# Kernel tuning notes

Measured on AMD Instinct MI355X. Metric: run time of the kernel, lower is better.

Reference implementation:

```python
import jax, jax.numpy as jnp
from jax import lax

D_MODEL = 1024
BATCH = 8
SEQ = 2048
DEPTH = 2

CTX_LEN = 256
GRID_W = 64
N_MOD = 9
D_FF = 2816
EPS = 1e-6
A_HEADS = 4
A_HEAD_DIM = 128
A_WIDTH = A_HEADS * A_HEAD_DIM
MLSTM_CHUNK = 128
CONV_W = 3
B_GROUPS = 4
B_GROUP_DIM = 128
B_WIDTH = B_GROUPS * B_GROUP_DIM
SGU_CHUNK = 128
EVEN_IN = 4 * A_WIDTH + 4 * A_HEADS + 2 * B_WIDTH
EVEN_MIX = A_WIDTH + B_WIDTH
C_HEADS = 16
C_KV_HEADS = 4
C_GROUP = C_HEADS // C_KV_HEADS
C_HEAD_DIM = 64
WINDOW = 128
ATTN_BLOCK = 128
ODD_QKV = (C_HEADS + 2 * C_KV_HEADS) * C_HEAD_DIM
ROPE_BASE = 10000.0
N_EVEN = (DEPTH + 1) // 2
N_ODD = DEPTH // 2


f32 = jnp.float32


def _rms_norm(t):
    tf = t.astype(f32)
    return (tf * lax.rsqrt(jnp.mean(tf * tf, axis=-1, keepdims=True) + EPS)).astype(t.dtype)


def _modulation(s, w, b):
    m = s @ w + b
    return m.reshape(s.shape[0], N_MOD, 1, D_MODEL)


def _modulate(h, shift, scale):
    return _rms_norm(h) * (1.0 + scale) + shift


def _swiglu(h, w_in, w_out):
    g, u = jnp.split(h @ w_in, 2, axis=-1)
    return (jax.nn.silu(g) * u) @ w_out


def _axial_rope_tables(T):
    rows = T // GRID_W
    row, col = jnp.meshgrid(jnp.arange(rows), jnp.arange(GRID_W), indexing='ij')
    n_freq = C_HEAD_DIM // 4
    inv = ROPE_BASE ** (-jnp.arange(n_freq, dtype=f32) / n_freq)
    ang = jnp.concatenate([row.reshape(-1, 1).astype(f32) * inv,
                           col.reshape(-1, 1).astype(f32) * inv], axis=-1)
    return jnp.cos(ang), jnp.sin(ang)


def _apply_rope(t, cos, sin):
    x1, x2 = t[..., 0::2], t[..., 1::2]
    cs = cos[None, :, None, :].astype(t.dtype)
    sn = sin[None, :, None, :].astype(t.dtype)
    return jnp.stack([x1 * cs - x2 * sn, x1 * sn + x2 * cs], axis=-1).reshape(t.shape)


def _centred_depthwise_conv(x, w):
    C = x.shape[-1]
    return lax.conv_general_dilated(x, w[:, None, :].astype(x.dtype), window_strides=(1,),
                                    padding=[(CONV_W // 2, CONV_W // 2)],
                                    dimension_numbers=('NWC', 'WIO', 'NWC'),
                                    feature_group_count=C)


def _zero_state(B_):
    return (jnp.zeros((B_, A_HEADS, A_HEAD_DIM, A_HEAD_DIM), f32),
            jnp.zeros((B_, A_HEADS, A_HEAD_DIM), f32),
            jnp.zeros((B_, A_HEADS), f32))


def _mlstm_chunkwise(q, k, v, ig, lf, state):
    B_, H, T, d = q.shape
    L = MLSTM_CHUNK
    N = T // L
    q = q.reshape(B_, H, N, L, d)
    k = k.reshape(B_, H, N, L, d)
    v = v.reshape(B_, H, N, L, d)
    ig = ig.reshape(B_, H, N, L)
    b = jnp.cumsum(lf.reshape(B_, H, N, L), axis=-1)
    g = b[..., -1]
    a = g[..., None] - b + ig
    m_loc = jnp.max(a, axis=-1)
    w = jnp.exp(a - m_loc[..., None])
    C_loc = jnp.einsum('bhnl,bhnld,bhnle->bhnde', w, k, v)
    n_loc = jnp.einsum('bhnl,bhnld->bhnd', w, k)

    def step(carry, xs):
        C, n, m = carry
        g_j, m_loc_j, C_loc_j, n_loc_j = xs
        m_new = jnp.maximum(g_j + m, m_loc_j)
        dec = jnp.exp(g_j + m - m_new)
        add = jnp.exp(m_loc_j - m_new)
        C_new = dec[..., None, None] * C + add[..., None, None] * C_loc_j
        n_new = dec[..., None] * n + add[..., None] * n_loc_j
        return (C_new, n_new, m_new), (C, n, m)

    xs = (jnp.moveaxis(g, 2, 0), jnp.moveaxis(m_loc, 2, 0),
          jnp.moveaxis(C_loc, 2, 0), jnp.moveaxis(n_loc, 2, 0))
    final, (C_prev, n_prev, m_prev) = lax.scan(step, state, xs)
    C_prev = jnp.moveaxis(C_prev, 0, 2)
    n_prev = jnp.moveaxis(n_prev, 0, 2)
    m_prev = jnp.moveaxis(m_prev, 0, 2)

    e = b + m_prev[..., None]
    tril = jnp.tril(jnp.ones((L, L), dtype=bool))
    Dm = jnp.where(tril, b[..., :, None] - b[..., None, :] + ig[..., None, :], -jnp.inf)
    m_t = jnp.maximum(e, jnp.max(Dm, axis=-1))
    S = jnp.einsum('bhntd,bhnsd->bhnts', q, k) * jnp.exp(Dm - m_t[..., None])
    inter = jnp.exp(e - m_t)
    num = (jnp.einsum('bhnts,bhnse->bhnte', S, v)
           + inter[..., None] * jnp.einsum('bhntd,bhnde->bhnte', q, C_prev))
    den = jnp.sum(S, axis=-1) + inter * jnp.einsum('bhntd,bhnd->bhnt', q, n_prev)
    h = num / jnp.maximum(jnp.abs(den), jnp.exp(-m_t))[..., None]
    return h.reshape(B_, H, T, d), final


def _flip(ts):
    return tuple(jnp.flip(t, axis=2) for t in ts)


def _even_stream_inputs(n, w_in, conv_w, gate_b):
    B_, T, _ = n.shape
    p = n @ w_in
    qk, v, o, gates, uv = jnp.split(
        p, [2 * A_WIDTH, 3 * A_WIDTH, 4 * A_WIDTH, 4 * A_WIDTH + 4 * A_HEADS], axis=-1)
    q, k = jnp.split(jax.nn.silu(_centred_depthwise_conv(qk, conv_w)), 2, axis=-1)

    def heads(t):
        return t.reshape(B_, T, A_HEADS, A_HEAD_DIM).transpose(0, 2, 1, 3).astype(f32)

    q, k, v = heads(q), heads(k) * (A_HEAD_DIM ** -0.5), heads(v)
    gt = (gates.astype(f32) + gate_b.reshape(-1).astype(f32)).reshape(B_, T, 4, A_HEADS).transpose(2, 0, 3, 1)
    fwd = (gt[0], jax.nn.log_sigmoid(gt[1]))
    bwd = (gt[2], jax.nn.log_sigmoid(gt[3]))
    return (q, k, v), fwd, bwd, o, uv


def _spatial_gating(uv, norm_g, ws, sb):
    u, v = jnp.split(jax.nn.gelu(uv), 2, axis=-1)
    v = _rms_norm(v) * norm_g
    B_, T, _ = v.shape
    vb = v.reshape(B_, T // SGU_CHUNK, SGU_CHUNK, B_GROUPS, B_GROUP_DIM)
    mixed = jnp.einsum('gpq,bnqgc->bnpgc', ws, vb) + sb.T[:, :, None]
    return u * mixed.reshape(B_, T, B_WIDTH)


def _even_output(hsum, o, uv, mnorm, sgu_g, ws, sb, w_out):
    B_, H, T, d = hsum.shape
    hn = hsum * lax.rsqrt(jnp.mean(hsum * hsum, axis=-1, keepdims=True) + EPS) * mnorm[None, :, None, :].astype(f32)
    h_a = jax.nn.sigmoid(o) * hn.transpose(0, 2, 1, 3).reshape(B_, T, A_WIDTH).astype(o.dtype)
    h_b = _spatial_gating(uv, sgu_g, ws, sb)
    return jnp.concatenate([h_a, h_b], axis=-1) @ w_out


def _even_mixer(nx, nc, w_in, w_out, conv_w, gate_b, mnorm, sgu_g, ws, sb, need_ctx):
    qkv_c, fw_c, bw_c, o_c, uv_c = _even_stream_inputs(nc, w_in, conv_w, gate_b)
    qkv_x, fw_x, bw_x, o_x, uv_x = _even_stream_inputs(nx, w_in, conv_w, gate_b)
    zero = _zero_state(nx.shape[0])
    hc_f, st_f = _mlstm_chunkwise(*qkv_c, *fw_c, zero)
    hc_b, st_b = _mlstm_chunkwise(*_flip(qkv_c), *_flip(bw_c), zero)
    hx_f, _ = _mlstm_chunkwise(*qkv_x, *fw_x, st_f)
    hx_b, _ = _mlstm_chunkwise(*_flip(qkv_x), *_flip(bw_x), st_b)
    yx = _even_output(hx_f + jnp.flip(hx_b, axis=2), o_x, uv_x, mnorm, sgu_g, ws, sb, w_out)
    yc = None
    if need_ctx:
        yc = _even_output(hc_f + jnp.flip(hc_b, axis=2), o_c, uv_c, mnorm, sgu_g, ws, sb, w_out)
    return yx, yc


def _softmax_with_sink(sink, *scores):
    ref = scores[0]
    s0 = jnp.broadcast_to(sink[None, :, :, None, None].astype(f32), ref.shape[:-1] + (1,))
    p = jax.nn.softmax(jnp.concatenate([s0] + [s.astype(f32) for s in scores], axis=-1), axis=-1)
    parts = []
    off = 1
    for s in scores:
        parts.append(p[..., off:off + s.shape[-1]])
        off += s.shape[-1]
    return parts


def _window_attention(q, k, v, kc, vc, sink):
    B_, T, _, _ = q.shape
    nb = T // ATTN_BLOCK
    scale = C_HEAD_DIM ** -0.5
    qb = (q * scale).reshape(B_, nb, ATTN_BLOCK, C_KV_HEADS, C_GROUP, C_HEAD_DIM).transpose(1, 0, 2, 3, 4, 5)
    pad = ((0, 0), (ATTN_BLOCK, ATTN_BLOCK), (0, 0), (0, 0))
    kp, vp = jnp.pad(k, pad), jnp.pad(v, pad)
    offs = jnp.arange(ATTN_BLOCK)
    band_offs = jnp.arange(3 * ATTN_BLOCK) - ATTN_BLOCK

    def block(args):
        qj, j = args
        start = j * ATTN_BLOCK
        kj = lax.dynamic_slice_in_dim(kp, start, 3 * ATTN_BLOCK, axis=1)
        vj = lax.dynamic_slice_in_dim(vp, start, 3 * ATTN_BLOCK, axis=1)
        qpos = start + offs
        kpos = start + band_offs
        valid = (jnp.abs(qpos[:, None] - kpos[None, :]) <= WINDOW) & (kpos[None, :] >= 0) & (kpos[None, :] < T)
        s_band = jnp.where(valid, jnp.einsum('bqhgd,bkhd->bhgqk', qj, kj).astype(f32), -jnp.inf)
        s_ctx = jnp.einsum('bqhgd,bkhd->bhgqk', qj, kc)
        p_ctx, p_band = _softmax_with_sink(sink, s_ctx, s_band)
        return (jnp.einsum('bhgqk,bkhd->bqhgd', p_ctx.astype(vc.dtype), vc)
                + jnp.einsum('bhgqk,bkhd->bqhgd', p_band.astype(vj.dtype), vj))

    out = lax.map(block, (qb, jnp.arange(nb)))
    return out.transpose(1, 0, 2, 3, 4, 5).reshape(B_, T, C_HEADS * C_HEAD_DIM)


def _context_attention(qc, kc, vc, sink):
    B_, Tc = qc.shape[:2]
    q = (qc * (C_HEAD_DIM ** -0.5)).reshape(B_, Tc, C_KV_HEADS, C_GROUP, C_HEAD_DIM)
    (p,) = _softmax_with_sink(sink, jnp.einsum('bqhgd,bkhd->bhgqk', q, kc))
    return jnp.einsum('bhgqk,bkhd->bqhgd', p.astype(vc.dtype), vc).reshape(B_, Tc, C_HEADS * C_HEAD_DIM)


def _odd_mixer(nx, nc, w_qkv, w_out, sink, cos, sin, need_ctx):
    B_, T, _ = nx.shape
    Tc = nc.shape[1]
    qdim = C_HEADS * C_HEAD_DIM
    kvdim = C_KV_HEADS * C_HEAD_DIM
    q, k, v = jnp.split(nx @ w_qkv, [qdim, qdim + kvdim], axis=-1)
    q = _apply_rope(q.reshape(B_, T, C_HEADS, C_HEAD_DIM), cos, sin)
    k = _apply_rope(k.reshape(B_, T, C_KV_HEADS, C_HEAD_DIM), cos, sin)
    v = v.reshape(B_, T, C_KV_HEADS, C_HEAD_DIM)
    kc, vc = jnp.split(nc @ w_qkv[:, qdim:], 2, axis=-1)
    kc = kc.reshape(B_, Tc, C_KV_HEADS, C_HEAD_DIM)
    vc = vc.reshape(B_, Tc, C_KV_HEADS, C_HEAD_DIM)
    sink = sink.reshape(C_KV_HEADS, C_GROUP)
    yx = _window_attention(q, k, v, kc, vc, sink) @ w_out
    yc = None
    if need_ctx:
        qc = (nc @ w_qkv[:, :qdim]).reshape(B_, Tc, C_HEADS, C_HEAD_DIM)
        yc = _context_attention(qc, kc, vc, sink) @ w_out
    return yx, yc


def setup_inputs(seed: int = 0) -> dict:
    key = jax.random.key(seed)
    ks = jax.random.split(key, 20)
    D = D_MODEL

    def nrm(k, shape, scale):
        return jax.random.normal(k, shape, jnp.float32) * scale
# ... rest of the reference not shown
```

## Files before the change

### kernel.hip

```cpp
#include <hip/hip_runtime.h>
#include <hip/hip_cooperative_groups.h>
#include <cstdio>
#include <cstdint>
namespace cg = cooperative_groups;
namespace pg8 {
#define PG8_LAS __attribute__((address_space(3)))
typedef unsigned short bf16_t;
typedef short bf16x8 __attribute__((ext_vector_type(8)));
typedef float f32x4 __attribute__((ext_vector_type(4)));
typedef unsigned u32x4 __attribute__((ext_vector_type(4)));
constexpr int BM = 256, BK = 64, HALF = 128, HTB = HALF * BK * 2  , STAGE_BYTES = 8 * HTB, NXCD = 8, WGM = 8;

__host__ __device__ __forceinline__ int lds_byte(int r, int c) { const int st = (r >> 4) * 2 + (c >> 5), rr = r & 15, cc = c & 31, ob = rr * 64 + cc * 2; return st * 1024 + (ob ^ (((ob >> 9) & 1) << 5)); }
__host__ __device__ __forceinline__ void stage_rc(int b, int& R, int& C) { const int st = b / 1024, sb = b % 1024, swz = sb ^ (((sb >> 9) & 1) << 5); R = (st >> 1) * 16 + swz / 64; C = (st & 1) * 32 + (swz % 64) / 2; }
__host__ __device__ __forceinline__ int perm32(int rho) { const int n = rho >> 4, i = rho & 15; return 8 * (i >> 2) + 4 * n + (i & 3); }

struct Unit { int pm, pn, k0, nt; };
struct Gemm { const bf16_t* A; const bf16_t* Bt; int M, N, K; };

struct StaticOrder {
    int nM, nN, nwg, G, c, ntf;
    __host__ __device__ void init(int M, int N, int G_, int c_, int K_) { nM = M / BM; nN = N / BM; nwg = nM * nN; G = G_; c = c_; ntf = K_ / BK; }
    __host__ __device__ __forceinline__ bool next(int i, Unit& u) const {
        const long L = (long)i * G + c; if (L >= nwg) return false;
// ... 262 lines not shown
                    for (int m = 0; m < 4; ++m) {
                        const size_t off = (size_t)(row0 + ai * HALF + m * 16) * D + col0 + bj * HALF + n * 16;
                        const f32x4 pv = gv * acc[ai][bj][m][n];
                        if (split) {
                            *(f32x4*)(pc + off - (size_t)MX * D) = pv;
                        } else {
                            const f32x4 b = *(const f32x4*)(base + off);
                            *(f32x4*)(outp + off) = b + pv;
                        }
                        if (m & 1) asm volatile("" ::: "memory");
                    }
            }
    }
};
struct EpiPlain {
    static constexpr bool PERM = true, AFTER_DRAIN = false;
    bf16_t* O; int ldc;
    __device__ __forceinline__ void operator()(const f32x4 (&acc)[2][2][4][2], const Unit& u, int wr, int wc, int fr, int fq) const {
        const int row0 = u.pm * BM + wr * 64 + fr, col0 = u.pn * BM + wc * 32 + 8 * fq;
#pragma unroll
        for (int ai = 0; ai < 2; ++ai)
#pragma unroll
            for (int m = 0; m < 4; ++m) {
                bf16_t* rowp = O + (size_t)(row0 + ai * HALF + m * 16) * ldc + col0;
#pragma unroll
                for (int bj = 0; bj < 2; ++bj) {
                    const f32x4 v0 = acc[ai][bj][m][0], v1 = acc[ai][bj][m][1];
                    u32x4 w; w.x = ::pk2(v0[0], v0[1]); w.y = ::pk2(v0[2], v0[3]); w.z = ::pk2(v1[0], v1[1]); w.w = ::pk2(v1[2], v1[3]);
                    *(u32x4*)(rowp + bj * HALF) = w;
                }
            }
    }
};
struct EpiQKV {
    static constexpr bool PERM = true, AFTER_DRAIN = false;
    bf16_t* O; const float* rope;
    __device__ __forceinline__ void operator()(const f32x4 (&acc)[2][2][4][2], const Unit& u, int wr, int wc, int fr, int fq) const {
        const int row0 = u.pm * BM + wr * 64 + fr;
        const bool isx = u.pm < 64;
#pragma unroll
        for (int bj = 0; bj < 2; ++bj) {
            const int col0 = u.pn * BM + bj * HALF + wc * 32 + 8 * fq;
            const bool dorope = isx && (col0 < 1280);
            const float qs = (col0 < 1024) ? 0.125f : 1.f;
            const int p0 = (col0 & 63) >> 1;
            const int f0 = p0 & 15;
#pragma unroll
            for (int ai = 0; ai < 2; ++ai)
#pragma unroll
                for (int m = 0; m < 4; ++m) {
                    const int row = row0 + ai * HALF + m * 16;
                    f32x4 v0 = acc[ai][bj][m][0] * qs, v1 = acc[ai][bj][m][1] * qs;
                    if (dorope) {
                        const int t = row & 2047;
                        const int pos = (p0 < 16) ? (t >> 6) : (t & 63);
                        const f32x4 cs0 = *(const f32x4*)(rope + (pos * 16 + f0) * 2), cs1 = *(const f32x4*)(rope + (pos * 16 + f0) * 2 + 4);
                        f32x4 r0, r1;
                        r0[0] = v0[0] * cs0[0] - v0[1] * cs0[1]; r0[1] = v0[0] * cs0[1] + v0[1] * cs0[0];
                        r0[2] = v0[2] * cs0[2] - v0[3] * cs0[3]; r0[3] = v0[2] * cs0[3] + v0[3] * cs0[2];
                        r1[0] = v1[0] * cs1[0] - v1[1] * cs1[1]; r1[1] = v1[0] * cs1[1] + v1[1] * cs1[0];
                        r1[2] = v1[2] * cs1[2] - v1[3] * cs1[3]; r1[3] = v1[2] * cs1[3] + v1[3] * cs1[2];
                        v0 = r0; v1 = r1;
                    }
                    u32x4 w; w.x = ::pk2(v0[0], v0[1]); w.y = ::pk2(v0[2], v0[3]); w.z = ::pk2(v1[0], v1[1]); w.w = ::pk2(v1[2], v1[3]);
                    *(u32x4*)(O + (size_t)row * NQKV + col0) = w;
                }
        }
    }
};
}

__device__ __forceinline__ void tr_item(const float* W, int ldw, int k0, int srccol0, bf16_t* WT, int K, int destrow0, LAS float* scr, int lane) {
#pragma unroll 8
    for (int i = 0; i < 32; ++i) { const int kk = 2 * i + (lane >> 5); scr[kk * 33 + (lane & 31)] = W[(size_t)(k0 + kk) * ldw + srccol0 + (lane & 31)]; }
    asm volatile("s_waitcnt lgkmcnt(0)" ::: "memory");
    const int c = lane & 7;
#pragma unroll
    for (int j = 0; j < 4; ++j) { const int n = (lane >> 3) + 8 * j; const LAS float* s = scr + (8 * c) * 33 + n;
        u32x4 o; o.x = pk2(s[0 * 33], s[1 * 33]); o.y = pk2(s[2 * 33], s[3 * 33]); o.z = pk2(s[4 * 33], s[5 * 33]); o.w = pk2(s[6 * 33], s[7 * 33]);
        *(u32x4*)(WT + (size_t)(destrow0 + n) * K + k0 + 8 * c) = o; }
    asm volatile("s_waitcnt lgkmcnt(0)" ::: "memory");
}

__device__ __forceinline__ void p0_phase(LAS unsigned char* lds) {
    int tid_ = threadIdx.x; asm volatile("" : "+v"(tid_)); const int tid = tid_, lane = tid & 63, wid = __builtin_amdgcn_readfirstlane(tid >> 6), G = gridDim.x;
    unsigned char* ws = KA(ws);
    {
        LAS float* s = (LAS float*)lds;
        LAS float* red = (LAS float*)(lds + 36864);
        for (int i = tid; i < 9 * 1024; i += NTHREADS) { const float v = (i < 8192) ? KA(c)[i] : KA(c_ctx)[i - 8192]; s[i] = v / (1.f + expf(-v)); }
        __syncthreads();
        float* mod = (float*)(ws + WS_MOD);
        for (int tile = blockIdx.x; tile < 288; tile += G) {
            const int l = tile / 144, cg = tile % 144, n = cg * 64 + lane, kg = wid;
            float acc[9];
#pragma unroll
            for (int bi = 0; bi < 9; ++bi) acc[bi] = 0.f;
            const float* wp = KA(ada_w) + ((size_t)l * 1024 + kg * 128) * 9216 + n;
#pragma unroll 4
            for (int kk = 0; kk < 128; ++kk) {
                const float w = wp[(size_t)kk * 9216];
#pragma unroll
                for (int bi = 0; bi < 9; ++bi) acc[bi] += s[bi * 1024 + kg * 128 + kk] * w;
            }
#pragma unroll
            for (int bi = 0; bi < 9; ++bi) red[(kg * 9 + bi) * 64 + lane] = acc[bi];
            __syncthreads();
            for (int i = tid; i < 576; i += NTHREADS) {
                const int bi = i >> 6, cc = i & 63; float sum = 0.f;
#pragma unroll
                for (int k2 = 0; k2 < 8; ++k2) sum += red[(k2 * 9 + bi) * 64 + cc];
                mod[((size_t)l * 9 + bi) * 9216 + cg * 64 + cc] = sum + KA(ada_b)[l * 9216 + cg * 64 + cc];
            }
            __syncthreads();
        }
    }
    {
        const int gt = blockIdx.x * NTHREADS + tid, GT = G * NTHREADS;
        float* wg = (float*)(ws + WS_WG);
        for (int i = gt; i < 16 * 1024; i += GT) { const int g = i >> 10, k = i & 1023; wg[i] = KA(even_w_in)[(size_t)k * 3088 + 2048 + g]; }
        float* rope = (float*)(ws + WS_ROPE);
        for (int i = gt; i < 64 * 16; i += GT) { const int pos = i >> 4, f = i & 15; const float inv = powf(10000.f, -(float)f / 16.f); const float ang = (float)pos * inv; rope[2 * i] = cosf(ang); rope[2 * i + 1] = sinf(ang); }
    }
    {
        LAS float* scr = (LAS float*)(lds + wid * 16384);
        const int gw = blockIdx.x * 8 + wid, NGW = G * 8;
        constexpr int I_IN = 16 * 176, I_OUT = 44 * 32, I_EIN = 16 * 96, I_SQ = 16 * 32, I_QKV = 16 * 48;
        constexpr int NITEMS = 4 * I_IN + 4 * I_OUT + I_EIN + I_SQ + I_QKV + I_SQ;
        for (int it = gw; it < NITEMS; it += NGW) {
            int r = it;
            if (r < 4 * I_IN) { const int mi = r / I_IN; r -= mi * I_IN; const int kb = r / 176, nb = r % 176; const int n0 = nb * 32;
                const int dest = (n0 < 2816) ? ((n0 >> 7) * 256 + (n0 & 127)) : ((((n0 - 2816) >> 7) * 256) + 128 + ((n0 - 2816) & 127));
                tr_item(KA(ffn_w_in) + (size_t)mi * 1024 * 5632, 5632, kb * 64, n0, (bf16_t*)(ws + WS_WIN + mi * SZ_WIN), 1024, dest, scr, lane); continue; }
            r -= 4 * I_IN;
            if (r < 4 * I_OUT) { const int mi = r / I_OUT; r -= mi * I_OUT; const int kb = r / 32, nb = r % 32;
                tr_item(KA(ffn_w_out) + (size_t)mi * 2816 * 1024, 1024, kb * 64, nb * 32, (bf16_t*)(ws + WS_WOUT + mi * SZ_WOUT), 2816, nb * 32, scr, lane); continue; }
            r -= 4 * I_OUT;
            if (r < I_EIN) { const int kb = r / 96, nb = r % 96; const int src = nb < 64 ? nb * 32 : 2064 + (nb - 64) * 32;
                tr_item(KA(even_w_in), 3088, kb * 64, src, (bf16_t*)(ws + WS_WEIN), 1024, nb * 32, scr, lane); continue; }
            r -= I_EIN;
            if (r < I_SQ) { const int kb = r / 32, nb = r % 32; tr_item(KA(even_w_out), 1024, kb * 64, nb * 32, (bf16_t*)(ws + WS_WEOUT), 1024, nb * 32, scr, lane); continue; }
            r -= I_SQ;
            if (r < I_QKV) { const int kb = r / 48, nb = r % 48; tr_item(KA(odd_w_qkv), 1536, kb * 64, nb * 32, (bf16_t*)(ws + WS_WQKV), 1024, nb * 32, scr, lane); continue; }
            r -= I_QKV;
            { const int kb = r / 32, nb = r % 32; tr_item(KA(odd_w_out), 1024, kb * 64, nb * 32, (bf16_t*)(ws + WS_WOOUT), 1024, nb * 32, scr, lane); }
        }
    }
}

template <bool GATES>
__device__ __forceinline__ void norm_phase(LAS unsigned char* lds, const float* hx, const float* hc, bf16_t* A0, const float* modl, int shift_i, int scale_i, int nrows,
                                           const float* wg, const float* gate_b, float* gates, float* copy_c) {
    int tid_ = threadIdx.x; asm volatile("" : "+v"(tid_)); const int tid = tid_, lane = tid & 63, wid = __builtin_amdgcn_readfirstlane(tid >> 6), G = gridDim.x;
    LAS float* wgs = (LAS float*)lds;
    if (GATES) { for (int i = tid; i < 16 * 1024 / 4; i += NTHREADS) ((LAS f32x4*)wgs)[i] = ((const f32x4*)wg)[i]; __syncthreads(); }
    const int R0 = blockIdx.x * 8 + wid, RS = G * 8;
    f32x4 vn[4], pn[4];
#define NORM_LOAD(R_) do { const bool isx_ = (R_) < MX; const float* src_ = isx_ ? hx + (size_t)(R_) * D : hc + (size_t)((R_) - MX) * D; \
        _Pragma("unroll") for (int j = 0; j < 4; ++j) { vn[j] = *(const f32x4*)(src_ + 256 * j + 4 * lane); \
            pn[j] = (copy_c && !isx_) ? *(const f32x4*)(copy_c + (size_t)((R_) - MX) * D + 256 * j + 4 * lane) : (f32x4){0.f, 0.f, 0.f, 0.f}; } } while (0)
    if (R0 < nrows) NORM_LOAD(R0);
    for (int R = R0; R < nrows; R += RS) {
        const bool isx = R < MX;
        const int bi = isx ? (R >> 11) : 8;
        const float* mb = modl + (size_t)bi * 9216;
        f32x4 v[4]; float ss = 0.f;
#pragma unroll
        for (int j = 0; j < 4; ++j) { v[j] = vn[j] + pn[j];
            if (copy_c && !isx) *(f32x4*)((float*)hc + (size_t)(R - MX) * D + 256 * j + 4 * lane) = v[j];
            ss += (v[j][0] * v[j][0] + v[j][1] * v[j][1]) + (v[j][2] * v[j][2] + v[j][3] * v[j][3]); }
        if (R + RS < nrows) NORM_LOAD(R + RS);
        const float rstd = 1.0f / sqrtf(wave_sum(ss) * (1.f / D) + EPS);
#pragma unroll
        for (int j = 0; j < 4; ++j) {
            const f32x4 sc = *(const f32x4*)(mb + scale_i * 1024 + 256 * j + 4 * lane), sh = *(const f32x4*)(mb + shift_i * 1024 + 256 * j + 4 * lane);
            v[j] = v[j] * rstd * (sc + 1.f) + sh;
            u32x2 w; w.x = pk2(v[j][0], v[j][1]); w.y = pk2(v[j][2], v[j][3]);
            *(u32x2*)(A0 + (size_t)R * D + 256 * j + 4 * lane) = w;
        }
        if (GATES) {
            float mine = 0.f;
#pragma unroll 1
            for (int g = 0; g < 16; ++g) {
                float d = 0.f;
#pragma unroll
                for (int j = 0; j < 4; ++j) { const f32x4 w = *(const LAS f32x4*)(wgs + g * 1024 + 256 * j + 4 * lane); d += (v[j][0] * w[0] + v[j][1] * w[1]) + (v[j][2] * w[2] + v[j][3] * w[3]); }
                d = wave_sum(d);
                if (lane == g) mine = d;
            }
            if (lane < 16) gates[(size_t)R * 16 + lane] = mine + gate_b[lane];
        }
    }
    if (GATES) __syncthreads();
}

__device__ __forceinline__ void qkprep_phase(LAS unsigned char* lds, const bf16_t* P, const float* convw, bf16_t* Qc, bf16_t* Kc, bf16_t* KcT) {
    int tid_ = threadIdx.x; asm volatile("" : "+v"(tid_)); const int tid = tid_;
    constexpr int LD = 136;
    LAS bf16_t* Tt = (LAS bf16_t*)lds;
    LAS float* cw = (LAS float*)(lds + 34816);
    const int seg = tid & 15;
    for (int unit = blockIdx.x; unit < 576; unit += gridDim.x) {
        const int h = unit & 3, gc = unit >> 2, n = gc % 18, b = gc / 18;
        const int sbase = n < 2 ? MX + b * CTXL : b * SEQ, T = n < 2 ? CTXL : SEQ, t0 = n < 2 ? n * 128 : (n - 2) * 128;
        for (int i = tid; i < 768; i += NTHREADS) { const int qk = i / 384, j = (i % 384) >> 7, ch = i & 127; cw[i] = convw[j * 1024 + qk * 512 + h * 128 + ch]; }
        __syncthreads();
#pragma unroll 1
        for (int it = 0; it < 4; ++it) {
            const int l = (tid + NTHREADS * it) >> 4;
            const int tin = t0 + l;
            const size_t R = (size_t)(sbase + tin);
            const bf16_t* pr = P + R * NEV + h * 128 + seg * 8;
            const u32x4 z = (u32x4){0u, 0u, 0u, 0u};
#pragma unroll
            for (int qk = 0; qk < 2; ++qk) {
                const bf16_t* pp = pr + qk * 512;
                const u32x4 c0 = *(const u32x4*)pp; const u32x4 pv = tin > 0 ? *(const u32x4*)(pp - NEV) : z; const u32x4 nx = tin < T - 1 ? *(const u32x4*)(pp + NEV) : z;
                float y[8];
#pragma unroll
                for (int hf = 0; hf < 2; ++hf) {
                    const f32x4 w0 = *(const LAS f32x4*)(cw + (qk * 3 + 0) * 128 + seg * 8 + 4 * hf), w1 = *(const LAS f32x4*)(cw + (qk * 3 + 1) * 128 + seg * 8 + 4 * hf), w2v = *(const LAS f32x4*)(cw + (qk * 3 + 2) * 128 + seg * 8 + 4 * hf);
                    y[4 * hf + 0] = w0[0] * bflo(pv[2 * hf]) + w1[0] * bflo(c0[2 * hf]) + w2v[0] * bflo(nx[2 * hf]);
                    y[4 * hf + 1] = w0[1] * bfhi(pv[2 * hf]) + w1[1] * bfhi(c0[2 * hf]) + w2v[1] * bfhi(nx[2 * hf]);
                    y[4 * hf + 2] = w0[2] * bflo(pv[2 * hf + 1]) + w1[2] * bflo(c0[2 * hf + 1]) + w2v[2] * bflo(nx[2 * hf + 1]);
                    y[4 * hf + 3] = w0[3] * bfhi(pv[2 * hf + 1]) + w1[3] * bfhi(c0[2 * hf + 1]) + w2v[3] * bfhi(nx[2 * hf + 1]);
                }
                const float scl = qk ? 0.08838834764831845f : 1.f;
                u32x4 o;
#pragma unroll
                for (int w2 = 0; w2 < 4; ++w2) o[w2] = pk2(silu_f(y[2 * w2]) * scl, silu_f(y[2 * w2 + 1]) * scl);
// ... 243 lines not shown
                const size_t R = (size_t)(rbase + 16 * wid + r);
#pragma unroll
                for (int jb = 0; jb < 8; ++jb) {
                    f32x4 acc = (f32x4){0.f, 0.f, 0.f, 0.f};
#pragma unroll
                    for (int ks = 0; ks < 4; ++ks) acc = mfma16(ldsfrag(lds + OFF_V + (16 * jb + r) * LDB + (32 * ks + 8 * q) * 2), wf[ks], acc);
                    const u32x2 uu = *(const u32x2*)(P + R * NEV + 2048 + g * 128 + 16 * jb + 4 * q);
                    u32x2 w; w.x = pk2(gelu_tanh(bflo(uu.x)) * (acc[0] + sbp), gelu_tanh(bfhi(uu.x)) * (acc[1] + sbp)); w.y = pk2(gelu_tanh(bflo(uu.y)) * (acc[2] + sbp), gelu_tanh(bfhi(uu.y)) * (acc[3] + sbp));
                    *(u32x2*)(A1 + R * D + 512 + g * 128 + 16 * jb + 4 * q) = w;
                }
            }
            __syncthreads();
        }
    }
}

__device__ __forceinline__ void combine_phase(const bf16_t* Hdir, const bf16_t* P, const float* mnorm, bf16_t* A1) {
    int tid_ = threadIdx.x; asm volatile("" : "+v"(tid_)); const int tid = tid_, lane = tid & 63, wid = __builtin_amdgcn_readfirstlane(tid >> 6);
    for (int R = blockIdx.x * 8 + wid; R < MT; R += gridDim.x * 8) {
        const int col = lane * 8;
        const u32x4 h0 = *(const u32x4*)(Hdir + (size_t)R * 512 + col), h1 = *(const u32x4*)(Hdir + ((size_t)MT + R) * 512 + col);
        float a[8];
#pragma unroll
        for (int k = 0; k < 4; ++k) { a[2 * k] = bflo(h0[k]) + bflo(h1[k]); a[2 * k + 1] = bfhi(h0[k]) + bfhi(h1[k]); }
        float ss = 0.f;
#pragma unroll
        for (int k = 0; k < 8; ++k) ss += a[k] * a[k];
        ss = row16_sum(ss);
        const float rstd = 1.0f / sqrtf(ss * (1.f / 128.f) + EPS);
        const f32x4 m0 = *(const f32x4*)(mnorm + col), m1 = *(const f32x4*)(mnorm + col + 4);
        const u32x4 ov = *(const u32x4*)(P + (size_t)R * NEV + 1536 + col);
        u32x4 w;
        w.x = pk2(sigmoid_f(bflo(ov[0])) * a[0] * rstd * m0[0], sigmoid_f(bfhi(ov[0])) * a[1] * rstd * m0[1]);
        w.y = pk2(sigmoid_f(bflo(ov[1])) * a[2] * rstd * m0[2], sigmoid_f(bfhi(ov[1])) * a[3] * rstd * m0[3]);
        w.z = pk2(sigmoid_f(bflo(ov[2])) * a[4] * rstd * m1[0], sigmoid_f(bfhi(ov[2])) * a[5] * rstd * m1[1]);
        w.w = pk2(sigmoid_f(bflo(ov[3])) * a[6] * rstd * m1[2], sigmoid_f(bfhi(ov[3])) * a[7] * rstd * m1[3]);
        *(u32x4*)(A1 + (size_t)R * D + col) = w;
    }
}

__device__ __forceinline__ void attn_phase(LAS unsigned char* lds, const bf16_t* QKV, const float* sink, bf16_t* A1) {
    int tid_ = threadIdx.x; asm volatile("" : "+v"(tid_)); const int tid = tid_, lane = tid & 63, wid = __builtin_amdgcn_readfirstlane(tid >> 6), r = lane & 15, q = lane >> 4;
    constexpr int LK = 72, LKB = LK * 2, OFF_K = 0, OFF_V = 9216, OFF_P = 18432, PSZ = 64 * LKB;
    LAS bf16_t* Ks = (LAS bf16_t*)(lds + OFF_K); LAS bf16_t* Vt = (LAS bf16_t*)(lds + OFF_V);
    LAS bf16_t* Ps = (LAS bf16_t*)(lds + OFF_P + wid * PSZ);
    const LAS unsigned char* Pb = lds + OFF_P + wid * PSZ;
    for (int unit = blockIdx.x; unit < 512; unit += gridDim.x) {
        asm volatile("" : "+s"(QKV), "+s"(A1));
        const int hk = unit & 3, j = (unit >> 2) & 15, b = unit >> 6;
        const int g = wid >> 1, hq = hk * 4 + g, tok0 = (wid & 1) * 64;
        const int qrow0 = b * SEQ + j * 128 + tok0;
        bf16x8 qf[4][2];
#pragma unroll
        for (int mt = 0; mt < 4; ++mt)
#pragma unroll
            for (int ks = 0; ks < 2; ++ks) qf[mt][ks] = *(const bf16x8*)(QKV + (size_t)(qrow0 + 16 * mt + r) * NQKV + hq * 64 + 32 * ks + 8 * q);
        float mrun[4], lrun[4]; f32x4 oacc[4][4];
        const float sk = sink[hq];
#pragma unroll
        for (int mt = 0; mt < 4; ++mt) { mrun[mt] = sk; lrun[mt] = 1.f;
#pragma unroll
            for (int dt = 0; dt < 4; ++dt) oacc[dt][mt] = (f32x4){0.f, 0.f, 0.f, 0.f}; }
        const int tfirst = 0, tlast = (j == 15) ? 7 : 9;
        u32x4 kvn, vvn;
        const unsigned voffk = (unsigned)(((tid >> 3) * NQKV + (tid & 7) * 8) * 2);
#define ATTN_TILE_ROW(ti_) ((ti_) < 4 ? MX + b * CTXL + (ti_) * 64 : b * SEQ + (j - 1 + (((ti_) - 4) >> 1)) * 128 + (((ti_) - 4) & 1) * 64)
#define ATTN_LOAD(ti_) do { const char* kp_ = (const char*)(QKV + (size_t)ATTN_TILE_ROW(ti_) * NQKV + 1024 + hk * 64); kvn = *(const u32x4*)(kp_ + voffk); vvn = *(const u32x4*)(kp_ + 512 + voffk); } while (0)
        ATTN_LOAD(tfirst);
        for (int ti = tfirst; ti <= tlast; ++ti) {
            if (j == 0 && (ti == 4 || ti == 5)) continue;
            int kpos0; bool band;
            if (ti < 4) { kpos0 = 0; band = false; }
            else { const int kb = j - 1 + ((ti - 4) >> 1); kpos0 = kb * 128 + ((ti - 4) & 1) * 64; band = (kb != j); }
            __syncthreads();
            {
                const int key = tid >> 3, sg = tid & 7;
                *(LAS u32x4*)(Ks + key * LK + sg * 8) = kvn;
#pragma unroll
                for (int w2 = 0; w2 < 4; ++w2) { Vt[(sg * 8 + 2 * w2) * LK + key] = (bf16_t)(vvn[w2] & 0xffffu); Vt[(sg * 8 + 2 * w2 + 1) * LK + key] = (bf16_t)(vvn[w2] >> 16); }
            }
            { int tn = ti + 1; if (j == 0 && tn == 4) tn = 6; if (tn <= tlast) ATTN_LOAD(tn); }
            __syncthreads();
            {
                bf16x8 kf0[4];
#pragma unroll
                for (int nt = 0; nt < 4; ++nt) kf0[nt] = ldsfrag(lds + OFF_K + (16 * nt + r) * LKB + (8 * q) * 2);
#pragma unroll
                for (int mt = 0; mt < 4; ++mt) {
                    f32x4 s[4];
#pragma unroll
                    for (int nt = 0; nt < 4; ++nt) { f32x4 a = (f32x4){0.f, 0.f, 0.f, 0.f}; a = mfma16(kf0[nt], qf[mt][0], a); a = mfma16(ldsfrag(lds + OFF_K + (16 * nt + r) * LKB + (32 + 8 * q) * 2), qf[mt][1], a); s[nt] = a; }
                    if (band) {
                        const int qp = j * 128 + tok0 + 16 * mt + r;
#pragma unroll
                        for (int nt = 0; nt < 4; ++nt)
#pragma unroll
                            for (int i = 0; i < 4; ++i) { const int df = qp - (kpos0 + 16 * nt + 4 * q + i); if (df > 128 || df < -128) s[nt][i] = -1e30f; }
                    }
                    float mx = fmaxf(fmaxf(fmaxf(s[0][0], s[0][1]), fmaxf(s[0][2], s[0][3])), fmaxf(fmaxf(s[1][0], s[1][1]), fmaxf(s[1][2], s[1][3])));
                    mx = fmaxf(mx, fmaxf(fmaxf(fmaxf(s[2][0], s[2][1]), fmaxf(s[2][2], s[2][3])), fmaxf(fmaxf(s[3][0], s[3][1]), fmaxf(s[3][2], s[3][3]))));
                    mx = fmaxf(mx, __shfl_xor(mx, 16)); mx = fmaxf(mx, __shfl_xor(mx, 32));
                    const float mn = fmaxf(mrun[mt], mx), alpha = __expf(mrun[mt] - mn);
                    float rsum = 0.f;
#pragma unroll
                    for (int nt = 0; nt < 4; ++nt) {
                        const float p0 = __expf(s[nt][0] - mn), p1 = __expf(s[nt][1] - mn), p2 = __expf(s[nt][2] - mn), p3 = __expf(s[nt][3] - mn);
                        rsum += (p0 + p1) + (p2 + p3);
                        u32x2 w; w.x = pk2(p0, p1); w.y = pk2(p2, p3);
                        *(LAS u32x2*)(Ps + (16 * mt + r) * LK + 16 * nt + 4 * q) = w;
                    }
                    rsum += __shfl_xor(rsum, 16); rsum += __shfl_xor(rsum, 32);
                    lrun[mt] = lrun[mt] * alpha + rsum; mrun[mt] = mn;
#pragma unroll
                    for (int dt = 0; dt < 4; ++dt) oacc[dt][mt] *= alpha;
                    asm volatile("" ::: "memory");
                }
            }
#pragma unroll
            for (int mt = 0; mt < 4; ++mt) {
                const bf16x8 p0 = ldsfrag(Pb + (16 * mt + r) * LKB + (8 * q) * 2), p1 = ldsfrag(Pb + (16 * mt + r) * LKB + (32 + 8 * q) * 2);
#pragma unroll
                for (int dt = 0; dt < 4; ++dt) {
                    oacc[dt][mt] = mfma16(ldsfrag(lds + OFF_V + (16 * dt + r) * LKB + (8 * q) * 2), p0, oacc[dt][mt]);
                    oacc[dt][mt] = mfma16(ldsfrag(lds + OFF_V + (16 * dt + r) * LKB + (32 + 8 * q) * 2), p1, oacc[dt][mt]);
                }
                asm volatile("" ::: "memory");
            }
        }
#pragma unroll
        for (int mt = 0; mt < 4; ++mt) { const float inv = 1.f / lrun[mt]; const size_t R = (size_t)(qrow0 + 16 * mt + r);
#pragma unroll
            for (int dt = 0; dt < 4; ++dt) { const f32x4 o = oacc[dt][mt] * inv; u32x2 w; w.x = pk2(o[0], o[1]); w.y = pk2(o[2], o[3]);
                *(u32x2*)(A1 + R * D + hq * 64 + 16 * dt + 4 * q) = w; } }
    }
    __syncthreads();
}

__device__ __forceinline__ void final_phase(float* out, const float* fnorm) {
    int tid_ = threadIdx.x; asm volatile("" : "+v"(tid_)); const int tid = tid_, lane = tid & 63, wid = __builtin_amdgcn_readfirstlane(tid >> 6);
    for (int R = blockIdx.x * 8 + wid; R < MX; R += gridDim.x * 8) {
        float* src = out + (size_t)R * D;
        f32x4 v[4]; float ss = 0.f;
#pragma unroll
        for (int j = 0; j < 4; ++j) { v[j] = *(const f32x4*)(src + 256 * j + 4 * lane); ss += (v[j][0] * v[j][0] + v[j][1] * v[j][1]) + (v[j][2] * v[j][2] + v[j][3] * v[j][3]); }
        const float rstd = 1.0f / sqrtf(wave_sum(ss) * (1.f / D) + EPS);
#pragma unroll
        for (int j = 0; j < 4; ++j) { const f32x4 w = *(const f32x4*)(fnorm + 256 * j + 4 * lane); *(f32x4*)(src + 256 * j + 4 * lane) = v[j] * rstd * w; }
    }
}

#define GAS __attribute__((address_space(1)))
typedef GAS unsigned gu32;
#define RLX_AGENT __ATOMIC_RELAXED, __HIP_MEMORY_SCOPE_AGENT
#define XB_TMO      128
#define XB_XCNT(j)  (256  + 64 * (j))
#define XB_XSUB(j)  (1280 + 64 * (j))
#define XB_XGEN(j)  (2304 + 64 * (j))
#define XB_TOP      3328
#define XB_TOPGEN   3392
#define XCD_BAR_WORDS 3456
#define XB_SPIN_CAP (1u << 18)

__device__ __forceinline__ unsigned xb_ld(unsigned* p)              { return __hip_atomic_load(p, __ATOMIC_RELAXED, __HIP_MEMORY_SCOPE_AGENT); }
__device__ __forceinline__ unsigned xb_add(unsigned* p, unsigned v) { return __hip_atomic_fetch_add(p, v, __ATOMIC_RELAXED, __HIP_MEMORY_SCOPE_AGENT); }
__device__ __forceinline__ unsigned xb_xcc_id() { return (unsigned)__builtin_amdgcn_s_getreg((3 << 11) | 20) & 0xFu; }
#define XB_SPIN(cond, bar) do { unsigned _sp = 0; while (cond) { __builtin_amdgcn_s_sleep(1); \
    if ((++_sp & 255u) == 0u) { if (xb_ld(&(bar)[XB_TMO])) break; if (_sp > XB_SPIN_CAP) { atomicAdd(&(bar)[XB_TMO], 1u); break; } } } } while (0)

struct XcdBarrier {
    unsigned* bar; unsigned x;
    volatile LAS unsigned* st;
};

__device__ __forceinline__ XcdBarrier xcd_barrier_post(unsigned* bar, volatile LAS unsigned* st) {
// ... 65 lines not shown
#define EN_ALL 1
#endif
#ifndef EN_P0
#define EN_P0 EN_ALL
#endif
#ifndef EN_NORM
#define EN_NORM EN_ALL
#endif
#ifndef EN_GEMM
#define EN_GEMM (EN_ALL ? 15 : 0)
#endif
#ifndef EN_MLSTM
#define EN_MLSTM EN_ALL
#endif
#ifndef EN_SGU
#define EN_SGU EN_ALL
#endif
#ifndef EN_COMB
#define EN_COMB EN_ALL
#endif
#ifndef EN_ATTN
#define EN_ATTN EN_ALL
#endif
#ifndef EN_FINAL
#define EN_FINAL EN_ALL
#endif
__global__ void __launch_bounds__(NTHREADS, 2) fwd_kernel(Args a_unused) {
    extern __shared__ __attribute__((aligned(16))) unsigned char lds_raw[];
    LAS unsigned char* lds = (LAS unsigned char*)lds_raw;
    cg::grid_group grid = cg::this_grid();
    unsigned char* ws = KA(ws);
    const int G = gridDim.x, c = blockIdx.x;
    float* Hx = KA(out); float* Hc = (float*)(ws + WS_HC);
    bf16_t* A0 = (bf16_t*)(ws + WS_A0); bf16_t* A1 = (bf16_t*)(ws + WS_A1); bf16_t* BIG = (bf16_t*)(ws + WS_BIG);
    bf16_t* Hdir = (bf16_t*)(ws + WS_A0);
    const float* mod = (const float*)(ws + WS_MOD);
    float* gates = (float*)(ws + WS_GATES);
    const int lo = KA(ph_lo), hi = KA(ph_hi);
    volatile LAS unsigned* barst = (volatile LAS unsigned*)(lds + LDS_BYTES - 16);
    if (threadIdx.x < 2) barst[threadIdx.x] = 0u;
    __syncthreads();
    XcdBarrier bar = xcd_barrier_post((unsigned*)(ws + WS_CTL), barst);
    enum { K_P0, K_NORM, K_NORMG, K_SWIGLU, K_RESID, K_PLAIN, K_QKV, K_MIX0, K_COMB, K_ATTN, K_FINAL, K_PREP };
    for (int ph = lo; ph < hi; ++ph) {
        const int layer = ph >= 13 ? 1 : 0;
        const int lp = ph >= 13 ? ph - 13 : ph - 1;
        const float* modl = mod + (size_t)layer * 9 * 9216;
        int kind = K_P0, M = MT, gi = 0, ffn = 0, Kd = 1024; float coef = 1.f;
        const bf16_t* Aop = A0; const bf16_t* Wop = nullptr;
        const float* bxp = Hx; const float* bcp = Hc;
        if (ph == 0) kind = K_P0;
        else if (ph == 23) kind = K_FINAL;
        else if (lp == 0) { kind = K_NORM; gi = 0; if (layer == 0) { bxp = KA(x); bcp = KA(ctx); } }
        else if (lp == 1) { kind = K_SWIGLU; ffn = layer * 2; }
        else if (lp == 2) { kind = K_RESID; Aop = BIG; Wop = (const bf16_t*)(ws + WS_WOUT + (size_t)(layer * 2) * SZ_WOUT); Kd = 2816; gi = 2; coef = 0.5f; if (layer == 0) { bxp = KA(x); bcp = KA(ctx); } }
        else if (layer == 0) {
            if (lp == 3) { kind = K_NORMG; gi = 3; }
            else if (lp == 4) kind = K_PLAIN;
            else if (lp == 5) kind = K_PREP;
            else if (lp == 6) kind = K_MIX0;
            else if (lp == 7) kind = K_COMB;
            else if (lp == 8) { kind = K_RESID; Aop = A1; Wop = (const bf16_t*)(ws + WS_WEOUT); gi = 5; }
            else if (lp == 9) { kind = K_NORM; gi = 6; }
            else if (lp == 10) { kind = K_SWIGLU; ffn = 1; }
            else { kind = K_RESID; Aop = BIG; Wop = (const bf16_t*)(ws + WS_WOUT + SZ_WOUT); Kd = 2816; gi = 8; coef = 0.5f; }
        } else {
            if (lp == 3) { kind = K_NORM; gi = 3; }
            else if (lp == 4) kind = K_QKV;
            else if (lp == 5) kind = K_ATTN;
            else if (lp == 6) { kind = K_RESID; Aop = A1; Wop = (const bf16_t*)(ws + WS_WOOUT); gi = 5; M = MX; }
            else if (lp == 7) { kind = K_NORM; gi = 6; M = MX; }
            else if (lp == 8) { kind = K_SWIGLU; ffn = 3; M = MX; }
            else { kind = K_RESID; Aop = BIG; Wop = (const bf16_t*)(ws + WS_WOUT + 3 * SZ_WOUT); Kd = 2816; gi = 8; coef = 0.5f; M = MX; }
        }
        const int nrep = ((REP_MASK >> kind) & 1) ? 2 : 1;
        for (int rep = 0; rep < nrep; ++rep) {
        if (rep == 1) { if (kind == K_RESID) { bxp = Hx; bcp = Hc; coef = 0.f; } __syncthreads(); }
        if (kind == K_P0) { if (EN_P0) p0_phase(lds); }
        else if (kind == K_NORM) { if (EN_NORM) norm_phase<false>(lds, bxp, bcp, A0, modl, gi, gi + 1, M, nullptr, nullptr, nullptr, (ph > 1 && M == MT) ? (float*)(ws + WS_PC) : nullptr); }
        else if (kind == K_NORMG) { if (EN_NORM) norm_phase<true>(lds, Hx, Hc, A0, modl, gi, gi + 1, M, (const float*)(ws + WS_WG), KA(mlstm_gate_b), gates, (float*)(ws + WS_PC)); }
        else if (kind == K_SWIGLU) { if (EN_GEMM & 1) { pg8::Gemm g{A0, (const bf16_t*)(ws + WS_WIN + (size_t)ffn * SZ_WIN), M, 5632, 1024}; pg8::StaticOrder S; S.init(M, 5632, G, c, 1024); pg8::EpiSwiglu E{BIG};
            pg8::gemm_phase<pg8::EpiSwiglu, pg8::StaticOrder, true, true>(lds, g, S, E); } }
        else if (kind == K_RESID) { if (EN_GEMM & 2) { pg8::Gemm g{Aop, Wop, M, 1024, Kd}; pg8::SplitCtxOrder S; S.init(1024, G, c, Kd, M == MT ? 64 : 0); pg8::EpiResid E{bxp, bcp, Hx, Hc, (float*)(ws + WS_PC), modl + gi * 1024, coef};
            pg8::gemm_phase<pg8::EpiResid, pg8::SplitCtxOrder, true, true>(lds, g, S, E); } }
        else if (kind == K_PLAIN) { if (EN_GEMM & 4) { pg8::Gemm g{A0, (const bf16_t*)(ws + WS_WEIN), MT, NEV, 1024}; pg8::StaticOrder S; S.init(MT, NEV, G, c, 1024); pg8::EpiPlain E{BIG, NEV};
            pg8::gemm_phase<pg8::EpiPlain, pg8::StaticOrder, true, true>(lds, g, S, E); } }
        else if (kind == K_QKV) { if (EN_GEMM & 8) { pg8::Gemm g{A0, (const bf16_t*)(ws + WS_WQKV), MT, NQKV, 1024}; pg8::StaticOrder S; S.init(MT, NQKV, G, c, 1024); pg8::EpiQKV E{BIG, (const float*)(ws + WS_ROPE)};
            pg8::gemm_phase<pg8::EpiQKV, pg8::StaticOrder, true, true>(lds, g, S, E); } }
        else if (kind == K_PREP) { if (EN_MLSTM && EN_PREP) qkprep_phase(lds, BIG, KA(mlstm_conv), (bf16_t*)(ws + WS_QC), (bf16_t*)(ws + WS_KC), (bf16_t*)(ws + WS_KCT)); if (EN_SGU) sgu_phase(lds, BIG, KA(sgu_norm), KA(sgu_ws), KA(sgu_b), A1); }
        else if (kind == K_MIX0) { if (EN_MLSTM) mlstm_phase(lds, BIG, gates, (const bf16_t*)(ws + WS_QC), (const bf16_t*)(ws + WS_KC), (const bf16_t*)(ws + WS_KCT), Hdir); }
        else if (kind == K_COMB) { if (EN_COMB) combine_phase(Hdir, BIG, KA(mlstm_norm), A1); }
        else if (kind == K_ATTN) { if (EN_ATTN) attn_phase(lds, BIG, KA(attn_sink), A1); }
        else { if (EN_FINAL) final_phase(Hx, KA(final_norm)); }
        }
        if (ph + 1 < hi) {
            if (ph == 0 && USE_CG_FIRST) {
                __syncthreads();
                if (threadIdx.x < 64) { __builtin_amdgcn_fence(__ATOMIC_RELEASE, "agent"); asm volatile("s_waitcnt vmcnt(0)" ::: "memory"); }
                grid.sync();
                if (threadIdx.x < 64) { __builtin_amdgcn_fence(__ATOMIC_ACQUIRE, "agent"); asm volatile("s_waitcnt vmcnt(0)" ::: "memory"); }
                __syncthreads();
            } else {
                for (int srep = 0; srep < NSYNC_REP; ++srep) xcd_barrier(bar);
            }
        }
    }
}

extern "C" void kernel_launch(void* const* d_in, const int* in_sizes, int n_in, void* d_out, int out_size, void* d_ws, size_t ws_size, hipStream_t stream) {
    static int grid = 0;
    if (grid == 0) {
        if (n_in != 20 || out_size != MX * D || ws_size < WS_END) { fprintf(stderr, "kernel_launch: unexpected problem (n_in %d out %d ws %zu need %zu)\n", n_in, out_size, ws_size, (size_t)WS_END); grid = -1; return; }
        int dev = 0, cus = 0, per_cu = 0;
        hipGetDevice(&dev);
        hipDeviceGetAttribute(&cus, hipDeviceAttributeMultiprocessorCount, dev);
        hipFuncSetAttribute((const void*)fwd_kernel, hipFuncAttributeMaxDynamicSharedMemorySize, LDS_BYTES);
        hipOccupancyMaxActiveBlocksPerMultiprocessor(&per_cu, (const void*)fwd_kernel, NTHREADS, LDS_BYTES);
        if (per_cu < 1) { fprintf(stderr, "kernel_launch: occupancy query says %d blocks per CU\n", per_cu); grid = -1; return; }
        grid = cus;
    }
    if (grid < 0) return;
    if (hipMemsetAsync((char*)d_ws + WS_CTL, 0, CTL_BYTES, stream) != hipSuccess) { fprintf(stderr, "kernel_launch: memset failed\n"); return; }
    Args a{};
#ifdef DBG_MEMSET
    hipMemsetAsync(d_ws, 0, WS_END, stream); hipMemsetAsync(d_out, 0, (size_t)out_size * 4, stream);
#endif
    a.x = (const float*)d_in[0]; a.c = (const float*)d_in[1]; a.ctx = (const float*)d_in[2]; a.c_ctx = (const float*)d_in[3]; a.ada_w = (const float*)d_in[4]; a.ada_b = (const float*)d_in[5];
    a.ffn_w_in = (const float*)d_in[6]; a.ffn_w_out = (const float*)d_in[7]; a.even_w_in = (const float*)d_in[8]; a.even_w_out = (const float*)d_in[9];
    a.mlstm_conv = (const float*)d_in[10]; a.mlstm_gate_b = (const float*)d_in[11]; a.mlstm_norm = (const float*)d_in[12]; a.sgu_norm = (const float*)d_in[13]; a.sgu_ws = (const float*)d_in[14]; a.sgu_b = (const float*)d_in[15];
    a.odd_w_qkv = (const float*)d_in[16]; a.odd_w_out = (const float*)d_in[17]; a.attn_sink = (const float*)d_in[18]; a.final_norm = (const float*)d_in[19];
    a.out = (float*)d_out; a.ws = (unsigned char*)d_ws;
#if MK_SINGLE
    a.ph_lo = 0; a.ph_hi = NPHASES;
    { void* args[] = {&a}; hipError_t e = hipLaunchCooperativeKernel((const void*)fwd_kernel, dim3(grid), dim3(NTHREADS), args, LDS_BYTES, stream);
      if (e != hipSuccess) fprintf(stderr, "cooperative launch failed: %s\n", hipGetErrorString(e)); }
#else
    for (int p = 0; p < NPHASES; ++p) { a.ph_lo = p; a.ph_hi = p + 1; void* args[] = {&a};
        hipError_t e = hipLaunchCooperativeKernel((const void*)fwd_kernel, dim3(grid), dim3(NTHREADS), args, LDS_BYTES, stream);
        if (e != hipSuccess) { fprintf(stderr, "launch %d failed: %s\n", p, hipGetErrorString(e)); break; } }
#endif
}
```

Baseline: 2.308 ms.

## Defer later-layer weight conversion into idle blocks during residual GEMM phases

The up-front transpose/convert of all weight matrices in the prologue phase now handles only FFN group 0. The remaining groups (even/odd mixer weights and later FFN weights) are converted lazily by blocks c>=64 after the first-rep residual GEMM over all tokens, which only uses the first 64 blocks for its context split. This shortens the serial prologue and hides conversion work behind phases where blocks would otherwise idle. It relies on each converted group being finished, via the following grid sync, before the phase that consumes it. The attention kernel also stops preloading the K fragments into registers and reloads them from LDS for each query tile, trading register pressure for extra LDS reads.

```diff
diff --git a/kernel.hip b/kernel.hip
--- a/kernel.hip
+++ b/kernel.hip
@@ -368,6 +368,34 @@
     asm volatile("s_waitcnt lgkmcnt(0)" ::: "memory");
 }
 
+__device__ __forceinline__ void convert_group(LAS unsigned char* lds, int grp, int worker, int nworkers) {
+    int tid_ = threadIdx.x; asm volatile("" : "+v"(tid_)); const int tid = tid_, lane = tid & 63, wid = __builtin_amdgcn_readfirstlane(tid >> 6);
+    unsigned char* ws = KA(ws);
+    LAS float* scr = (LAS float*)(lds + wid * 16384);
+    constexpr int I_IN = 16 * 176, I_OUT = 44 * 32, I_EIN = 16 * 96, I_SQ = 16 * 32, I_QKV = 16 * 48;
+    const int n2 = grp == 1 ? I_EIN : (grp == 2 ? I_QKV : 0), n3 = (grp == 1 || grp == 2) ? I_SQ : 0;
+    const int total = I_IN + I_OUT + n2 + n3;
+    for (int it = worker + wid; it < total; it += nworkers) {
+        int r = it;
+        if (r < I_IN) { const int kb = r / 176, nb = r % 176; const int n0 = nb * 32;
+            const int dest = (n0 < 2816) ? ((n0 >> 7) * 256 + (n0 & 127)) : ((((n0 - 2816) >> 7) * 256) + 128 + ((n0 - 2816) & 127));
+            tr_item(KA(ffn_w_in) + (size_t)grp * 1024 * 5632, 5632, kb * 64, n0, (bf16_t*)(ws + WS_WIN + grp * SZ_WIN), 1024, dest, scr, lane); continue; }
+        r -= I_IN;
+        if (r < I_OUT) { const int kb = r / 32, nb = r % 32;
+            tr_item(KA(ffn_w_out) + (size_t)grp * 2816 * 1024, 1024, kb * 64, nb * 32, (bf16_t*)(ws + WS_WOUT + grp * SZ_WOUT), 2816, nb * 32, scr, lane); continue; }
+        r -= I_OUT;
+        if (r < n2) {
+            if (grp == 1) { const int kb = r / 96, nb = r % 96; const int src = nb < 64 ? nb * 32 : 2064 + (nb - 64) * 32;
+                tr_item(KA(even_w_in), 3088, kb * 64, src, (bf16_t*)(ws + WS_WEIN), 1024, nb * 32, scr, lane); }
+            else { const int kb = r / 48, nb = r % 48; tr_item(KA(odd_w_qkv), 1536, kb * 64, nb * 32, (bf16_t*)(ws + WS_WQKV), 1024, nb * 32, scr, lane); }
+            continue; }
+        r -= n2;
+        { const int kb = r / 32, nb = r % 32;
+          if (grp == 1) tr_item(KA(even_w_out), 1024, kb * 64, nb * 32, (bf16_t*)(ws + WS_WEOUT), 1024, nb * 32, scr, lane);
+          else tr_item(KA(odd_w_out), 1024, kb * 64, nb * 32, (bf16_t*)(ws + WS_WOOUT), 1024, nb * 32, scr, lane); }
+    }
+}
+
 __device__ __forceinline__ void p0_phase(LAS unsigned char* lds) {
     int tid_ = threadIdx.x; asm volatile("" : "+v"(tid_)); const int tid = tid_, lane = tid & 63, wid = __builtin_amdgcn_readfirstlane(tid >> 6), G = gridDim.x;
     unsigned char* ws = KA(ws);
@@ -408,30 +436,7 @@
         float* rope = (float*)(ws + WS_ROPE);
         for (int i = gt; i < 64 * 16; i += GT) { const int pos = i >> 4, f = i & 15; const float inv = powf(10000.f, -(float)f / 16.f); const float ang = (float)pos * inv; rope[2 * i] = cosf(ang); rope[2 * i + 1] = sinf(ang); }
     }
-    {
-        LAS float* scr = (LAS float*)(lds + wid * 16384);
-        const int gw = blockIdx.x * 8 + wid, NGW = G * 8;
-        constexpr int I_IN = 16 * 176, I_OUT = 44 * 32, I_EIN = 16 * 96, I_SQ = 16 * 32, I_QKV = 16 * 48;
-        constexpr int NITEMS = 4 * I_IN + 4 * I_OUT + I_EIN + I_SQ + I_QKV + I_SQ;
-        for (int it = gw; it < NITEMS; it += NGW) {
-            int r = it;
-            if (r < 4 * I_IN) { const int mi = r / I_IN; r -= mi * I_IN; const int kb = r / 176, nb = r % 176; const int n0 = nb * 32;
-                const int dest = (n0 < 2816) ? ((n0 >> 7) * 256 + (n0 & 127)) : ((((n0 - 2816) >> 7) * 256) + 128 + ((n0 - 2816) & 127));
-                tr_item(KA(ffn_w_in) + (size_t)mi * 1024 * 5632, 5632, kb * 64, n0, (bf16_t*)(ws + WS_WIN + mi * SZ_WIN), 1024, dest, scr, lane); continue; }
-            r -= 4 * I_IN;
-            if (r < 4 * I_OUT) { const int mi = r / I_OUT; r -= mi * I_OUT; const int kb = r / 32, nb = r % 32;
-                tr_item(KA(ffn_w_out) + (size_t)mi * 2816 * 1024, 1024, kb * 64, nb * 32, (bf16_t*)(ws + WS_WOUT + mi * SZ_WOUT), 2816, nb * 32, scr, lane); continue; }
-            r -= 4 * I_OUT;
-            if (r < I_EIN) { const int kb = r / 96, nb = r % 96; const int src = nb < 64 ? nb * 32 : 2064 + (nb - 64) * 32;
-                tr_item(KA(even_w_in), 3088, kb * 64, src, (bf16_t*)(ws + WS_WEIN), 1024, nb * 32, scr, lane); continue; }
-            r -= I_EIN;
-            if (r < I_SQ) { const int kb = r / 32, nb = r % 32; tr_item(KA(even_w_out), 1024, kb * 64, nb * 32, (bf16_t*)(ws + WS_WEOUT), 1024, nb * 32, scr, lane); continue; }
-            r -= I_SQ;
-            if (r < I_QKV) { const int kb = r / 48, nb = r % 48; tr_item(KA(odd_w_qkv), 1536, kb * 64, nb * 32, (bf16_t*)(ws + WS_WQKV), 1024, nb * 32, scr, lane); continue; }
-            r -= I_QKV;
-            { const int kb = r / 32, nb = r % 32; tr_item(KA(odd_w_out), 1024, kb * 64, nb * 32, (bf16_t*)(ws + WS_WOOUT), 1024, nb * 32, scr, lane); }
-        }
-    }
+    convert_group(lds, 0, blockIdx.x * 8, G * 8);
 }
 
 template <bool GATES>
@@ -841,14 +846,11 @@
             { int tn = ti + 1; if (j == 0 && tn == 4) tn = 6; if (tn <= tlast) ATTN_LOAD(tn); }
             __syncthreads();
             {
-                bf16x8 kf0[4];
-#pragma unroll
-                for (int nt = 0; nt < 4; ++nt) kf0[nt] = ldsfrag(lds + OFF_K + (16 * nt + r) * LKB + (8 * q) * 2);
 #pragma unroll
                 for (int mt = 0; mt < 4; ++mt) {
                     f32x4 s[4];
 #pragma unroll
-                    for (int nt = 0; nt < 4; ++nt) { f32x4 a = (f32x4){0.f, 0.f, 0.f, 0.f}; a = mfma16(kf0[nt], qf[mt][0], a); a = mfma16(ldsfrag(lds + OFF_K + (16 * nt + r) * LKB + (32 + 8 * q) * 2), qf[mt][1], a); s[nt] = a; }
+                    for (int nt = 0; nt < 4; ++nt) { f32x4 a = (f32x4){0.f, 0.f, 0.f, 0.f}; a = mfma16(ldsfrag(lds + OFF_K + (16 * nt + r) * LKB + (8 * q) * 2), qf[mt][0], a); a = mfma16(ldsfrag(lds + OFF_K + (16 * nt + r) * LKB + (32 + 8 * q) * 2), qf[mt][1], a); s[nt] = a; }
                     if (band) {
                         const int qp = j * 128 + tok0 + 16 * mt + r;
 #pragma unroll
@@ -1080,7 +1082,9 @@
         else if (kind == K_SWIGLU) { if (EN_GEMM & 1) { pg8::Gemm g{A0, (const bf16_t*)(ws + WS_WIN + (size_t)ffn * SZ_WIN), M, 5632, 1024}; pg8::StaticOrder S; S.init(M, 5632, G, c, 1024); pg8::EpiSwiglu E{BIG};
             pg8::gemm_phase<pg8::EpiSwiglu, pg8::StaticOrder, true, true>(lds, g, S, E); } }
         else if (kind == K_RESID) { if (EN_GEMM & 2) { pg8::Gemm g{Aop, Wop, M, 1024, Kd}; pg8::SplitCtxOrder S; S.init(1024, G, c, Kd, M == MT ? 64 : 0); pg8::EpiResid E{bxp, bcp, Hx, Hc, (float*)(ws + WS_PC), modl + gi * 1024, coef};
-            pg8::gemm_phase<pg8::EpiResid, pg8::SplitCtxOrder, true, true>(lds, g, S, E); } }
+            pg8::gemm_phase<pg8::EpiResid, pg8::SplitCtxOrder, true, true>(lds, g, S, E);
+            const int cgrp = (rep == 0 && M == MT && Kd == 2816) ? (layer == 0 ? (lp == 2 ? 1 : 2) : 3) : 0;
+            if (cgrp != 0 && c >= 64 && G > 64) convert_group(lds, cgrp, (c - 64) * 8, (G - 64) * 8); } }
         else if (kind == K_PLAIN) { if (EN_GEMM & 4) { pg8::Gemm g{A0, (const bf16_t*)(ws + WS_WEIN), MT, NEV, 1024}; pg8::StaticOrder S; S.init(MT, NEV, G, c, 1024); pg8::EpiPlain E{BIG, NEV};
             pg8::gemm_phase<pg8::EpiPlain, pg8::StaticOrder, true, true>(lds, g, S, E); } }
         else if (kind == K_QKV) { if (EN_GEMM & 8) { pg8::Gemm g{A0, (const bf16_t*)(ws + WS_WQKV), MT, NQKV, 1024}; pg8::StaticOrder S; S.init(MT, NQKV, G, c, 1024); pg8::EpiQKV E{BIG, (const float*)(ws + WS_ROPE)};
```

New measurement: 2.271 ms. No clear change (-1.6%).
